# Optimization experiments

Measured on AMD Instinct MI355X. Metric: run time of the kernel, lower is better.

Reference implementation:

```python
import math
import jax
import jax.numpy as jnp
from jax import lax
import numpy as np

D_MODEL = 1024
BATCH = 4
SEQ = 8192
DEPTH = 2

HEAD_DIM = 64
SB_HEADS = 4
MOBA_HEADS = 4
NSA_HEADS = 8
NSA_KV_GROUPS = 2
NSA_HPG = NSA_HEADS // NSA_KV_GROUPS
N_BRANCHES = 3
SB_WIDTH = SB_HEADS * HEAD_DIM
MOBA_WIDTH = MOBA_HEADS * HEAD_DIM
NSA_WIDTH = NSA_HEADS * HEAD_DIM
NSA_KV_WIDTH = NSA_KV_GROUPS * HEAD_DIM
N_IN = 3 * SB_WIDTH + 3 * MOBA_WIDTH + NSA_WIDTH + 6 * NSA_KV_WIDTH + N_BRANCHES * NSA_HEADS + N_BRANCHES * D_MODEL

SB_Q_BLOCK = 128
SPARSE_Q_BLOCK = 64
MOBA_BLOCK = 256
MOBA_TOPK = 3
CMP_BLOCK = 32
CMP_STRIDE = 16
CMP_HIDDEN = 4 * HEAD_DIM
SLC_BLOCK = 64
SLC_TOPN = 16
WINDOW = 512
N_BUCKETS = 32
REL_MAX_DISTANCE = 128
N_BIAS_HEADS = MOBA_HEADS + NSA_HEADS
D_FF = -(-8 * D_MODEL // (3 * 256)) * 256
NORM_EPS = 1e-6
NEG = -1e30
BIG = 1e30
TINY = 1e-30


def rms_norm(x, g):
    xf = x.astype(jnp.float32)
    y = xf * lax.rsqrt(jnp.mean(xf * xf, axis=-1, keepdims=True) + NORM_EPS)
    return (y * g.astype(jnp.float32)).astype(x.dtype)


def masked_softmax(logits, mask):
    l = jnp.where(mask, logits.astype(jnp.float32), NEG)
    p = jnp.where(mask, jnp.exp(l - jnp.max(l, axis=-1, keepdims=True)), 0.0)
    return p / jnp.maximum(jnp.sum(p, axis=-1, keepdims=True), TINY)


def t5_bucket(dist):
    n = jnp.maximum(dist, 0)
    max_exact = N_BUCKETS // 2
    nf = jnp.maximum(n, 1).astype(jnp.float32)
    large = max_exact + (jnp.log(nf / max_exact) / math.log(REL_MAX_DISTANCE / max_exact) * (N_BUCKETS - max_exact)).astype(jnp.int32)
    large = jnp.minimum(large, N_BUCKETS - 1)
    return jnp.where(n < max_exact, n, large)


def to_heads(t, n_heads):
    b, s, _ = t.shape
    return t.reshape(b, s, n_heads, HEAD_DIM).transpose(0, 2, 1, 3)


def from_heads(t):
    b, h, s, d = t.shape
    return t.transpose(0, 2, 1, 3).reshape(b, s, h * d)


def stick_breaking_attention(q, k, v):
    s_len = q.shape[2]
    scale = HEAD_DIM ** -0.5
    outs = []
    for blk in range(s_len // SB_Q_BLOCK):
        q0 = blk * SB_Q_BLOCK
        kl = q0 + SB_Q_BLOCK
        z = jnp.einsum('bhqd,bhkd->bhqk', q[:, :, q0:kl], k[:, :, :kl]).astype(jnp.float32) * scale
        causal = jnp.arange(kl)[None, :] < (q0 + jnp.arange(SB_Q_BLOCK))[:, None]
        log_stay = jnp.where(causal, jax.nn.log_sigmoid(-z), 0.0)
        log_after = lax.cumsum(log_stay, axis=3, reverse=True) - log_stay
        a = jnp.where(causal, jnp.exp(jax.nn.log_sigmoid(z) + log_after), 0.0)
        outs.append(jnp.einsum('bhqk,bhkd->bhqd', a.astype(v.dtype), v[:, :, :kl]))
    return jnp.concatenate(outs, axis=2)


def moba_attention(q, k, v, tbl):
    b, h, s_len, d = q.shape
    qb = SPARSE_Q_BLOCK
    nblk = -(-s_len // MOBA_BLOCK)
    pad = nblk * MOBA_BLOCK - s_len
    kp = jnp.pad(k, ((0, 0), (0, 0), (0, pad), (0, 0)))
    vp = jnp.pad(v, ((0, 0), (0, 0), (0, pad), (0, 0)))
    kb = kp.reshape(b, h, nblk, MOBA_BLOCK, d)
    vb = vp.reshape(b, h, nblk, MOBA_BLOCK, d)
    kmean = jnp.mean(kb.astype(jnp.float32), axis=3).astype(k.dtype)
    topk = min(MOBA_TOPK, nblk)
    scale = HEAD_DIM ** -0.5
    bi = jnp.arange(b)[:, None, None, None]
    hi = jnp.arange(h)[None, :, None, None]
    hb = jnp.arange(h)[None, :, None, None, None]
    in_blk = jnp.arange(MOBA_BLOCK)
    blk_ids = jnp.arange(nblk)

    def chunk(c):
        q0 = c * qb
        tpos = q0 + jnp.arange(qb)
        cur = q0 // MOBA_BLOCK
        qc = lax.dynamic_slice_in_dim(q, q0, qb, axis=2)
        score = jnp.einsum('bhqd,bhnd->bhqn', qc, kmean).astype(jnp.float32)
        score = jnp.where(blk_ids < cur, score, NEG)
        _, idx = lax.top_k(score, topk)
        k_sel = kb[bi, hi, idx]
        v_sel = vb[bi, hi, idx]
        pos_sel = idx[..., None] * MOBA_BLOCK + in_blk
        l_sel = jnp.einsum('bhqd,bhqnkd->bhqnk', qc, k_sel).astype(jnp.float32) * scale
        l_sel = l_sel + tbl[hb, t5_bucket(tpos[:, None, None] - pos_sel)]
        own0 = cur * MOBA_BLOCK
        k_own = lax.dynamic_slice_in_dim(kp, own0, MOBA_BLOCK, axis=2)
        v_own = lax.dynamic_slice_in_dim(vp, own0, MOBA_BLOCK, axis=2)
        dist_own = tpos[:, None] - (own0 + in_blk)[None, :]
        l_own = jnp.einsum('bhqd,bhkd->bhqk', qc, k_own).astype(jnp.float32) * scale + tbl[:, t5_bucket(dist_own)]
        m_sel = jnp.broadcast_to((jnp.arange(topk) < cur)[:, None], (topk, MOBA_BLOCK)).reshape(topk * MOBA_BLOCK)
        mask = jnp.concatenate([jnp.broadcast_to(m_sel, (qb, topk * MOBA_BLOCK)), dist_own >= 0], axis=-1)
        logits = jnp.concatenate([l_sel.reshape(b, h, qb, topk * MOBA_BLOCK), l_own], axis=-1)
        p = masked_softmax(logits, mask)
        p_sel = p[..., :topk * MOBA_BLOCK].reshape(b, h, qb, topk, MOBA_BLOCK).astype(v.dtype)
        p_own = p[..., topk * MOBA_BLOCK:].astype(v.dtype)
        return jnp.einsum('bhqnk,bhqnkd->bhqd', p_sel, v_sel) + jnp.einsum('bhqk,bhkd->bhqd', p_own, v_own)

    o = lax.map(chunk, jnp.arange(s_len // qb))
    return o.transpose(1, 2, 0, 3, 4).reshape(b, h, s_len, d)


def nsa_compress(t, pos, w1, w2):
    b, g, s_len, d = t.shape
    n_cmp = (s_len - CMP_BLOCK) // CMP_STRIDE + 1
    idx = np.arange(n_cmp)[:, None] * CMP_STRIDE + np.arange(CMP_BLOCK)[None, :]
    blocks = (t[:, :, idx] + pos).reshape(b, g, n_cmp, CMP_BLOCK * d)
    return jax.nn.gelu(blocks @ w1) @ w2


def nsa_attention(q, k_cmp, v_cmp, k_slc, v_slc, k_win, v_win, gates, k_cmp_norm, cmp_pos, cmp_w1, cmp_w2, tbl):
    b, g, hpg, s_len, d = q.shape
    qb = SPARSE_Q_BLOCK
    scale = HEAD_DIM ** -0.5
    n_cmp = (s_len - CMP_BLOCK) // CMP_STRIDE + 1
    cmp_start = np.arange(n_cmp) * CMP_STRIDE
    cmp_end = jnp.asarray(cmp_start + CMP_BLOCK - 1)
    kc = rms_norm(nsa_compress(k_cmp, cmp_pos[0], cmp_w1[0], cmp_w2[0]), k_cmp_norm)
    vc = nsa_compress(v_cmp, cmp_pos[1], cmp_w1[1], cmp_w2[1])
    n_slc = s_len // SLC_BLOCK
    slc_start = np.arange(n_slc) * SLC_BLOCK
    overlap = jnp.asarray(((cmp_start[:, None] < slc_start[None, :] + SLC_BLOCK)
                           & (cmp_start[:, None] + CMP_BLOCK > slc_start[None, :])).astype(np.float32))
    n_sel = min(SLC_TOPN, n_slc)
    ks_blk = k_slc.reshape(b, g, n_slc, SLC_BLOCK, d)
    vs_blk = v_slc.reshape(b, g, n_slc, SLC_BLOCK, d)
    kw_pad = jnp.pad(k_win, ((0, 0), (0, 0), (WINDOW, 0), (0, 0)))
    vw_pad = jnp.pad(v_win, ((0, 0), (0, 0), (WINDOW, 0), (0, 0)))
    bi = jnp.arange(b)[:, None, None, None]
    gi = jnp.arange(g)[None, :, None, None]
    gb = jnp.arange(g)[None, :, None, None, None, None]
    hb = jnp.arange(hpg)[None, None, :, None, None, None]
    blk_ids = jnp.arange(n_slc)
    in_blk = jnp.arange(SLC_BLOCK)
    win_off = jnp.arange(qb + WINDOW)

    def chunk(c):
        q0 = c * qb
        tpos = q0 + jnp.arange(qb)
        qc = lax.dynamic_slice_in_dim(q, q0, qb, axis=3)
        dist_c = tpos[:, None] - cmp_end[None, :]
        l_c = jnp.einsum('bghqd,bgnd->bghqn', qc, kc).astype(jnp.float32) * scale + tbl[:, :, t5_bucket(dist_c)]
        p_c = masked_softmax(l_c, dist_c >= 0)
        o_c = jnp.einsum('bghqn,bgnd->bghqd', p_c.astype(vc.dtype), vc)
        imp = jnp.einsum('bghqn,nm->bgqm', p_c, overlap)
        cur = tpos // SLC_BLOCK
        forced = (blk_ids == 0) | (blk_ids == cur[:, None]) | (blk_ids == cur[:, None] - 1)
        score = jnp.where(forced, BIG, imp)
        score = jnp.where(blk_ids <= cur[:, None], score, NEG)
        _, sidx = lax.top_k(score, n_sel)
        k_sel = ks_blk[bi, gi, sidx]
        v_sel = vs_blk[bi, gi, sidx]
        dist_s = tpos[:, None, None] - (sidx[..., None] * SLC_BLOCK + in_blk)
        l_s = jnp.einsum('bghqd,bgqnkd->bghqnk', qc, k_sel).astype(jnp.float32) * scale
        l_s = l_s + tbl[gb, hb, t5_bucket(dist_s)[:, :, None]]
        p_s = masked_softmax(l_s.reshape(b, g, hpg, qb, n_sel * SLC_BLOCK),
                             (dist_s >= 0).reshape(b, g, 1, qb, n_sel * SLC_BLOCK))
        o_s = jnp.einsum('bghqnk,bgqnkd->bghqd', p_s.reshape(b, g, hpg, qb, n_sel, SLC_BLOCK).astype(v_sel.dtype), v_sel)
        kwin = lax.dynamic_slice_in_dim(kw_pad, q0, qb + WINDOW, axis=2)
        vwin = lax.dynamic_slice_in_dim(vw_pad, q0, qb + WINDOW, axis=2)
        pos_w = q0 - WINDOW + win_off
        dist_w = tpos[:, None] - pos_w[None, :]
        m_w = (dist_w >= 0) & (dist_w < WINDOW) & (pos_w >= 0)[None, :]
        l_w = jnp.einsum('bghqd,bgkd->bghqk', qc, kwin).astype(jnp.float32) * scale + tbl[:, :, t5_bucket(dist_w)]
        p_w = masked_softmax(l_w, m_w)
        o_w = jnp.einsum('bghqk,bgkd->bghqd', p_w.astype(vwin.dtype), vwin)
        return o_c, o_s, o_w

    o_c, o_s, o_w = lax.map(chunk, jnp.arange(s_len // qb))

    def unchunk(o):
        return o.transpose(1, 2, 3, 0, 4, 5).reshape(b, g, hpg, s_len, d)

    return gates[0] * unchunk(o_c) + gates[1] * unchunk(o_s) + gates[2] * unchunk(o_w)


def split_points():
    widths = [SB_WIDTH] * 3 + [MOBA_WIDTH] * 3 + [NSA_WIDTH] + [NSA_KV_WIDTH] * 6 + [N_BRANCHES * NSA_HEADS, N_BRANCHES * D_MODEL]
    return [int(p) for p in np.cumsum(widths)[:-1]]


def hybrid_layer(x, rel_bias, attn_norm, w_in, moba_q_norm, moba_k_norm, nsa_q_norm, nsa_k_norm,
                 nsa_cmp_pos, nsa_cmp_w1, nsa_cmp_w2, w_branch, w_out, ffn_norm, w_gate_up, w_down):
    b, s_len, _ = x.shape
    h = rms_norm(x, attn_norm)
    (sb_q, sb_k, sb_v, mb_q, mb_k, mb_v, ns_q, ns_kc, ns_vc, ns_ks, ns_vs, ns_kw, ns_vw,
     ns_gate, br_gate) = jnp.split(h @ w_in, split_points(), axis=-1)
    tbl = rel_bias.T
    o_a = from_heads(stick_breaking_attention(to_heads(sb_q, SB_HEADS), to_heads(sb_k, SB_HEADS), to_heads(sb_v, SB_HEADS)))
    o_b = from_heads(moba_attention(rms_norm(to_heads(mb_q, MOBA_HEADS), moba_q_norm),
# ... rest of the reference not shown
```

## Files before the change

kernel.hip:

```cpp
#include <hip/hip_runtime.h>
#include <hip/hip_cooperative_groups.h>
#include <cstdio>
#include <cstdint>
namespace cg = cooperative_groups;
namespace pg8 {
#define PG8_LAS __attribute__((address_space(3)))
typedef unsigned short bf16_t;
typedef short bf16x8 __attribute__((ext_vector_type(8)));
typedef float f32x4 __attribute__((ext_vector_type(4)));
typedef unsigned u32x4 __attribute__((ext_vector_type(4)));
constexpr int BM = 256, BK = 64, HALF = 128, HTB = HALF * BK * 2  , STAGE_BYTES = 8 * HTB, NXCD = 8, WGM = 8;

__host__ __device__ __forceinline__ int lds_byte(int r, int c) { const int st = (r >> 4) * 2 + (c >> 5), rr = r & 15, cc = c & 31, ob = rr * 64 + cc * 2; return st * 1024 + (ob ^ (((ob >> 9) & 1) << 5)); }
__host__ __device__ __forceinline__ void stage_rc(int b, int& R, int& C) { const int st = b / 1024, sb = b % 1024, swz = sb ^ (((sb >> 9) & 1) << 5); R = (st >> 1) * 16 + swz / 64; C = (st & 1) * 32 + (swz % 64) / 2; }
__host__ __device__ __forceinline__ int perm32(int rho) { const int n = rho >> 4, i = rho & 15; return 8 * (i >> 2) + 4 * n + (i & 3); }

struct Unit { int pm, pn; };
struct Gemm { const bf16_t* A; const bf16_t* Bt; int M, N, K, lda, ldb; };

struct StaticOrder {
    int nM, nN, nwg, G, c;
    __host__ __device__ void init(int M, int N, int G_, int c_) { nM = M / BM; nN = N / BM; nwg = nM * nN; G = G_; c = c_; }
    __host__ __device__ bool next(int i, Unit& u) const {
        const long L = (long)i * G + c; if (L >= nwg) return false;
// ... 136 lines not shown
typedef __bf16 bf16x2_t __attribute__((ext_vector_type(2)));

constexpr int MTOK = 32768, DM = 1024, SEQ = 8192;
constexpr int NIN = 5912, NINP = 6144, DFF = 2816;
constexpr float L2E = 1.4426950408889634f;
constexpr size_t MiB = 1048576;
constexpr size_t WS_CTL = 0, WS_WIN = 1 * MiB, WS_WBR = 13 * MiB, WS_WOUT = 15 * MiB, WS_WGU = 17 * MiB, WS_WDN = 28 * MiB, WS_WC1 = 34 * MiB,
                 WS_SMALL = 36 * MiB, WS_CMPH = 37 * MiB, WS_KC = 45 * MiB, WS_VCT = 45 * MiB + 512 * 1024, WS_NSG = 46 * MiB,
                 WS_H = 49 * MiB  , WS_A = 113 * MiB  ,
                 WS_B = 305 * MiB  , WS_END = 481 * MiB;
constexpr size_t HB_SBQ = 0, HB_SBK = 16, HB_SBVT = 32, HB_MBQ = 48, HB_MBK = 64, HB_MBVT = 80, HB_NSQ = 96, HB_KCR = 128, HB_VCR = 136,
                 HB_KS = 144, HB_VST = 152, HB_KW = 160, HB_VWT = 168;
constexpr int LDS_BYTES = 147456;
constexpr int ATT_BT = 36864, ATT_MISC = 50688, ATT_SEL = 50944, ATT_X = 51968, ATT_OA = 93952;

struct Params { const float* in[16]; float* out; unsigned char* ws; };

__device__ __forceinline__ unsigned pk2(float lo, float hi) { f32x2_t v = {lo, hi}; bf16x2_t b = __builtin_convertvector(v, bf16x2_t); return __builtin_bit_cast(unsigned, b); }
__device__ __forceinline__ float bf2f(unsigned v16) { return __uint_as_float(v16 << 16); }
__device__ __forceinline__ float bflo(unsigned w) { return __uint_as_float(w << 16); }
__device__ __forceinline__ float bfhi(unsigned w) { return __uint_as_float(w & 0xffff0000u); }
__device__ __forceinline__ float wave_sum(float v) { v += __shfl_xor(v, 1); v += __shfl_xor(v, 2); v += __shfl_xor(v, 4); v += __shfl_xor(v, 8); v += __shfl_xor(v, 16); v += __shfl_xor(v, 32); return v; }
__device__ __forceinline__ float wave_max(float v) { v = fmaxf(v, __shfl_xor(v, 1)); v = fmaxf(v, __shfl_xor(v, 2)); v = fmaxf(v, __shfl_xor(v, 4)); v = fmaxf(v, __shfl_xor(v, 8)); v = fmaxf(v, __shfl_xor(v, 16)); v = fmaxf(v, __shfl_xor(v, 32)); return v; }
__device__ __forceinline__ float sigmoidf_(float x) { return __builtin_amdgcn_rcpf(1.0f + __expf(-x)); }
__device__ __forceinline__ float ex2(float x) { return __builtin_amdgcn_exp2f(x); }
__device__ __forceinline__ float lg2(float x) { return __builtin_amdgcn_logf(x); }

template <int MAP> __device__ __forceinline__ int mapcol(int p) {
    const int pn = p >> 8, q = p & 255, bj = q >> 7, wc = (q >> 5) & 3, n = (q >> 4) & 1, fq = (q >> 2) & 3, e = q & 3;
    const int lc = 64 * wc + 32 * bj + 8 * fq + 4 * n + e;
    if (MAP == 3) return p;
    if (MAP == 0) return 256 * pn + lc;
    if (MAP == 1) { if (pn <= 10) return 256 * pn + lc; if (pn == 11) return lc < 24 ? 2816 + lc : -1; return 2840 + 256 * (pn - 12) + lc; }
    const int j = 128 * pn + 32 * wc + 8 * fq + 4 * n + e; return bj ? DFF + j : j;
}

struct EpiRes {
    static constexpr bool PERM = false, AFTER_DRAIN = false;
    const float* res; float* out;
    __device__ __forceinline__ void operator()(const f32x4 (&acc)[2][2][4][2], const pg8::Unit& u, int wr, int wc, int fr_, int fq_) const {
        int fr = fr_, fq = fq_; asm volatile("" : "+v"(fr), "+v"(fq));
#pragma unroll
        for (int ai = 0; ai < 2; ++ai)
#pragma unroll
            for (int m = 0; m < 4; ++m) { const unsigned row = (unsigned)(u.pm * 256 + 128 * ai + 64 * wr + 16 * m + fr);
#pragma unroll
                for (int bj = 0; bj < 2; ++bj)
#pragma unroll
                    for (int n = 0; n < 2; ++n) { const unsigned o = row * 1024u + (unsigned)(u.pn * 256 + 64 * wc + 32 * bj + 8 * fq + 4 * n);
                        const f32x4 r = *(const f32x4*)(res + o); *(f32x4*)(out + o) = r + acc[ai][bj][m][n]; }
                __builtin_amdgcn_sched_barrier(0); }
    }
};
struct EpiSwiglu {
    static constexpr bool PERM = false, AFTER_DRAIN = false;
    bf16_t* act;
    __device__ __forceinline__ void operator()(const f32x4 (&acc)[2][2][4][2], const pg8::Unit& u, int wr, int wc, int fr_, int fq_) const {
        int fr = fr_, fq = fq_; asm volatile("" : "+v"(fr), "+v"(fq));
#pragma unroll
        for (int ai = 0; ai < 2; ++ai)
#pragma unroll
            for (int m = 0; m < 4; ++m) { const unsigned row = (unsigned)(u.pm * 256 + 128 * ai + 64 * wr + 16 * m + fr);
                float v[8];
#pragma unroll
                for (int n = 0; n < 2; ++n)
#pragma unroll
                    for (int e = 0; e < 4; ++e) { const float g = acc[ai][0][m][n][e], up = acc[ai][1][m][n][e]; v[4 * n + e] = g * sigmoidf_(g) * up; }
                u32x4 w; w.x = pk2(v[0], v[1]); w.y = pk2(v[2], v[3]); w.z = pk2(v[4], v[5]); w.w = pk2(v[6], v[7]);
                *(u32x4*)(act + (row * 2816u + (unsigned)(u.pn * 128 + 32 * wc + 8 * fq))) = w; }
    }
};
template <int MODE> struct EpiBranch {
    static constexpr bool PERM = false, AFTER_DRAIN = false;
    const bf16_t* brg; bf16_t* mix; int s;
    __device__ __forceinline__ void operator()(const f32x4 (&acc)[2][2][4][2], const pg8::Unit& u, int wr, int wc, int fr_, int fq_) const {
        int fr = fr_, fq = fq_; asm volatile("" : "+v"(fr), "+v"(fq));
#pragma unroll
        for (int ai = 0; ai < 2; ++ai)
#pragma unroll
            for (int m = 0; m < 4; ++m) { const unsigned row = (unsigned)(u.pm * 256 + 128 * ai + 64 * wr + 16 * m + fr);
#pragma unroll
                for (int bj = 0; bj < 2; ++bj)
#pragma unroll
                    for (int n = 0; n < 2; ++n) { const unsigned c = (unsigned)(u.pn * 256 + 64 * wc + 32 * bj + 8 * fq + 4 * n);
                        const u32x2 g = *(const u32x2*)(brg + (row * 3072u + 1024u * (unsigned)s + c));
                        u32x2 o = {0u, 0u}; if (MODE) o = *(const u32x2*)(mix + (row * 1024u + c));
                        const f32x4 a = acc[ai][bj][m][n];
                        u32x2 w;
                        w.x = pk2(bflo(o.x) + bflo(g.x) * a[0], bfhi(o.x) + bfhi(g.x) * a[1]);
                        w.y = pk2(bflo(o.y) + bflo(g.y) * a[2], bfhi(o.y) + bfhi(g.y) * a[3]);
                        *(u32x2*)(mix + (row * 1024u + c)) = w; }
                __builtin_amdgcn_sched_barrier(0); }
    }
};
struct EpiCmp1 {
    static constexpr bool PERM = false, AFTER_DRAIN = false;
    const float* bias; float* hid;
    __device__ __forceinline__ void operator()(const f32x4 (&acc)[2][2][4][2], const pg8::Unit& u, int wr, int wc, int fr_, int fq_) const {
        int fr = fr_, fq = fq_; asm volatile("" : "+v"(fr), "+v"(fq));
#pragma unroll
        for (int ai = 0; ai < 2; ++ai)
#pragma unroll
            for (int m = 0; m < 4; ++m) { const unsigned row = (unsigned)(u.pm * 256 + 128 * ai + 64 * wr + 16 * m + fr);
#pragma unroll
                for (int bj = 0; bj < 2; ++bj)
#pragma unroll
                    for (int n = 0; n < 2; ++n) { const int c = 64 * wc + 32 * bj + 8 * fq + 4 * n;
                        const f32x4 b = *(const f32x4*)(bias + c); f32x4 x = acc[ai][bj][m][n] + b, y;
#pragma unroll
                        for (int e = 0; e < 4; ++e) { const float t = x[e], z = 0.7978845608028654f * (t + 0.044715f * t * t * t);
                            const float th = 1.0f - 2.0f * __builtin_amdgcn_rcpf(1.0f + __expf(2.0f * z)); y[e] = 0.5f * t * (1.0f + th); }
                        *(f32x4*)(hid + (row * 256u + (unsigned)c)) = y; } }
    }
};
struct EpiStoreF32 {
    static constexpr bool PERM = false, AFTER_DRAIN = false;
    float* hid;
    __device__ __forceinline__ void operator()(const f32x4 (&acc)[2][2][4][2], const pg8::Unit& u, int wr, int wc, int fr_, int fq_) const {
        int fr = fr_, fq = fq_; asm volatile("" : "+v"(fr), "+v"(fq));
#pragma unroll
// ... 34 lines not shown
#pragma unroll
                        for (int n = 0; n < 2; ++n)
#pragma unroll
                            for (int e = 0; e < 4; ++e) v[bj][4 * n + e] = acc[ai][bj][m][n][e];
                    float sc = qs;
                    if (norm) { float ss = 0.f;
#pragma unroll
                        for (int bj = 0; bj < 2; ++bj)
#pragma unroll
                            for (int j = 0; j < 8; ++j) ss += v[bj][j] * v[bj][j];
                        ss += __shfl_xor(ss, 16); ss += __shfl_xor(ss, 32);
                        sc = qs * __builtin_amdgcn_rsqf(ss * (1.0f / 64.0f) + 1e-6f);
#pragma unroll
                        for (int bj = 0; bj < 2; ++bj) { const f32x4 w0 = *(const f32x4*)(nw + 32 * bj + 8 * fq), w1 = *(const f32x4*)(nw + 32 * bj + 8 * fq + 4);
#pragma unroll
                            for (int e = 0; e < 4; ++e) { v[bj][e] *= w0[e]; v[bj][4 + e] *= w1[e]; } } }
                    if (!trans) {
#pragma unroll
                        for (int bj = 0; bj < 2; ++bj) { u32x4 w; w.x = pk2(v[bj][0] * sc, v[bj][1] * sc); w.y = pk2(v[bj][2] * sc, v[bj][3] * sc); w.z = pk2(v[bj][4] * sc, v[bj][5] * sc); w.w = pk2(v[bj][6] * sc, v[bj][7] * sc);
                            *(u32x4*)(base + (unsigned)(((b * H + hh) * SEQ + s) * 64 + 32 * bj + 8 * fq)) = w; }
                    } else {
#pragma unroll
                        for (int bj = 0; bj < 2; ++bj)
#pragma unroll
                            for (int j = 0; j < 8; j += 2) { const unsigned w = pk2(v[bj][j], v[bj][j + 1]); bf16_t* d = base + (unsigned)(((b * H + hh) * 64 + 32 * bj + 8 * fq + j) * SEQ + s);
                                d[0] = (bf16_t)(w & 0xffffu); d[SEQ] = (bf16_t)(w >> 16); }
                    } }
        } else if (t == 11) {
            if (wc == 0 && fq < 3) {
#pragma unroll
                for (int ai = 0; ai < 2; ++ai)
#pragma unroll
                    for (int m = 0; m < 4; ++m) { const unsigned row = (unsigned)(u.pm * 256 + 128 * ai + 64 * wr + 16 * m + fr);
#pragma unroll
                        for (int n = 0; n < 2; ++n) { f32x4 y;
#pragma unroll
                            for (int e = 0; e < 4; ++e) y[e] = sigmoidf_(acc[ai][0][m][n][e]);
                            *(f32x4*)(nsg + (row * 24u + (unsigned)(8 * fq + 4 * n))) = y; } }
            }
        } else {
#pragma unroll
            for (int ai = 0; ai < 2; ++ai)
#pragma unroll
                for (int m = 0; m < 4; ++m) { const unsigned row = (unsigned)(u.pm * 256 + 128 * ai + 64 * wr + 16 * m + fr);
#pragma unroll
                    for (int bj = 0; bj < 2; ++bj) { const f32x4 a0 = acc[ai][bj][m][0], a1 = acc[ai][bj][m][1]; u32x2 w;
                        w.x = gq8(a0[0]) | (gq8(a0[1]) << 8) | (gq8(a0[2]) << 16) | (gq8(a0[3]) << 24);
                        w.y = gq8(a1[0]) | (gq8(a1[1]) << 8) | (gq8(a1[2]) << 16) | (gq8(a1[3]) << 24);
                        *(u32x2*)((unsigned char*)brg + (row * 3072u + (unsigned)((t - 12) * 256 + 64 * wc + 32 * bj + 8 * fq))) = w; } }
        }
    }
};

template <int MAP> __device__ __forceinline__ void prep_w(const float* __restrict__ W, int K, int ldw, bf16_t* __restrict__ Bt, int Np, int ldb, LAS unsigned char* lds, int tid, int bx, int G) {
    const int ntp = Np >> 6, ntiles = ntp * (K >> 6), w = tid >> 6, lane = tid & 63;
    float v[8];
    int tile = bx;
    if (tile < ntiles) { const int tk = tile / ntp, tp = tile - tk * ntp; const int col = mapcol<MAP>(tp * 64 + lane); const float* s = W + (size_t)(tk * 64 + 8 * w) * ldw + (col < 0 ? 0 : col);
#pragma unroll
        for (int i = 0; i < 8; ++i) v[i] = col >= 0 ? s[(size_t)i * ldw] : 0.f; }
    for (; tile < ntiles; tile += G) {
        const int tk = tile / ntp, tp = tile - tk * ntp;
        u32x4 pw; pw.x = pk2(v[0], v[1]); pw.y = pk2(v[2], v[3]); pw.z = pk2(v[4], v[5]); pw.w = pk2(v[6], v[7]);
        *(LAS u32x4*)(lds + lane * 144 + w * 16) = pw;
        __syncthreads();
        const int nx = tile + G;
        if (nx < ntiles) { const int tk2 = nx / ntp, tp2 = nx - tk2 * ntp; const int col = mapcol<MAP>(tp2 * 64 + lane); const float* s = W + (size_t)(tk2 * 64 + 8 * w) * ldw + (col < 0 ? 0 : col);
#pragma unroll
            for (int i = 0; i < 8; ++i) v[i] = col >= 0 ? s[(size_t)i * ldw] : 0.f; }
        { const int p = tid >> 3, pc = tid & 7; const u32x4 o = *(LAS const u32x4*)(lds + p * 144 + pc * 16);
            *(u32x4*)(Bt + (size_t)(tp * 64 + p) * ldb + tk * 64 + pc * 8) = o; }
        __syncthreads();
    }
}
__device__ __forceinline__ void rmsnorm_rows(const float* __restrict__ x, const float* __restrict__ g, bf16_t* __restrict__ h, int gwave, int nwaves, int lane) {
    for (int row = gwave; row < MTOK; row += nwaves) {
        const f32x4* xr = (const f32x4*)(x + (size_t)row * DM); f32x4 v[4]; float ss = 0.f;
#pragma unroll
        for (int i = 0; i < 4; ++i) { v[i] = xr[lane + 64 * i]; ss += v[i][0] * v[i][0] + v[i][1] * v[i][1] + v[i][2] * v[i][2] + v[i][3] * v[i][3]; }
        ss = wave_sum(ss); const float rs = __builtin_amdgcn_rsqf(ss * (1.0f / DM) + 1e-6f);
#pragma unroll
        for (int i = 0; i < 4; ++i) { const f32x4 gv = ((const f32x4*)g)[lane + 64 * i]; u32x2 w; w.x = pk2(v[i][0] * rs * gv[0], v[i][1] * rs * gv[1]); w.y = pk2(v[i][2] * rs * gv[2], v[i][3] * rs * gv[3]);
            *(u32x2*)(h + (size_t)row * DM + (lane + 64 * i) * 4) = w; }
    }
}

#define MFMA32(a, b, c) __builtin_amdgcn_mfma_f32_32x32x16_bf16((a), (b), (c), 0, 0, 0)
__device__ __forceinline__ void stage_ld(const bf16_t* K, const bf16_t* Vt, int ldvt, int key0, int tid, u32x4& rk, u32x4& rv) {
    const int row = tid >> 3, pc = tid & 7;
    rk = *(const u32x4*)(K + (size_t)(key0 + row) * 64 + pc * 8);
    rv = *(const u32x4*)(Vt + (size_t)row * ldvt + key0 + pc * 8);
}
__device__ __forceinline__ void stage_st(LAS unsigned char* lds, int buf, int tid, const u32x4& rk, const u32x4& rv) {
    const int row = tid >> 3, pc = tid & 7; LAS unsigned char* p = lds + buf * 18432 + row * 144 + pc * 16;
    *(LAS u32x4*)p = rk; *(LAS u32x4*)(p + 9216) = rv;
}
__device__ __forceinline__ void load_q(const bf16_t* qrow, int h, bf16x8 (&qf)[4]) {
#pragma unroll
    for (int kk = 0; kk < 4; ++kk) qf[kk] = *(const bf16x8*)(qrow + 16 * kk + 8 * h);
}
__device__ __forceinline__ f32x16 qk_sub(LAS const unsigned char* ks, int sub, const bf16x8 (&qf)[4], int r, int h, float init = 0.f) {
    const int pr = (r & 0x13) | ((r & 4) << 1) | ((r & 8) >> 1);
    LAS const unsigned char* p = ks + (32 * sub + pr) * 144 + h * 16;
    f32x16 st;
#pragma unroll
    for (int i = 0; i < 16; ++i) st[i] = init;
#pragma unroll
    for (int kk = 0; kk < 4; ++kk) { const bf16x8 kf = *(LAS const bf16x8*)(p + kk * 32); st = MFMA32(kf, qf[kk], st); }
    return st;
}
__device__ __forceinline__ void pv_sub(LAS const unsigned char* vs, int sub, const f32x16& p, f32x16 (&ot)[2], int r, int h) {
#pragma unroll
    for (int j = 0; j < 2; ++j) {
        u32x4 w; w.x = pk2(p[8 * j], p[8 * j + 1]); w.y = pk2(p[8 * j + 2], p[8 * j + 3]); w.z = pk2(p[8 * j + 4], p[8 * j + 5]); w.w = pk2(p[8 * j + 6], p[8 * j + 7]);
        const bf16x8 pf = __builtin_bit_cast(bf16x8, w);
#pragma unroll
        for (int mt = 0; mt < 2; ++mt) { const bf16x8 vf = *(LAS const bf16x8*)(vs + (32 * mt + r) * 144 + (32 * sub + 16 * j + 8 * h) * 2); ot[mt] = MFMA32(vf, pf, ot[mt]); }
    }
}
constexpr int BT_N = 288, BT_FAR = 64 + 223;
template <int MODE> __device__ __forceinline__ void soft_sub(f32x16& st, float& lsum, bool lane_valid, int dist0, int dmax, LAS const float* bt) {
    if (MODE == 0) {
// ... 372 lines not shown
            _Pragma("unroll") for (int p2 = 0; p2 < 8; ++p2) { const unsigned tv = tot[rt_][ct_][p2]; \
                tot[rt_][ct_][p2] = pk2(fmaf(gg[2 * p2], seg[rt_][ct_][2 * p2], bflo(tv)), fmaf(gg[2 * p2 + 1], seg[rt_][ct_][2 * p2 + 1], bfhi(tv))); seg[rt_][ct_][2 * p2] = 0.f; seg[rt_][ct_][2 * p2 + 1] = 0.f; } }
        if (segend) { FG_GLD(g0, 0, 0); FG_GLD(g1, 0, 1); }
        FG_COMPUTE(1);
        if (segend) {
            FG_GATE(g0, 0, 0); FG_GLD(g0, 1, 0); FG_ACC(0, 0);
            FG_GATE(g1, 0, 1); FG_GLD(g1, 1, 1); FG_ACC(0, 1);
            FG_GATE(g0, 1, 0); FG_ACC(1, 0);
            FG_GATE(g1, 1, 1); FG_ACC(1, 1);
        }
#undef FG_GLD
#undef FG_GATE
#undef FG_ACC
        fg_st(lds, tid, ra0, rb0);
        FG_BAR();
    }
#undef FG_COMPUTE
#undef FG_BAR
#pragma unroll
    for (int rt = 0; rt < 2; ++rt)
#pragma unroll
        for (int ct = 0; ct < 2; ++ct) { const int tok0 = pm * 256 + 64 * wr + 32 * rt, n0 = pn * 128 + 64 * wc + 32 * ct;
#pragma unroll
            for (int p2 = 0; p2 < 8; ++p2) { const int tr = 8 * (p2 >> 1) + 4 * h + 2 * (p2 & 1); const unsigned tv = tot[rt][ct][p2];
                *(LAS unsigned short*)(patch + tr * 80 + r * 2) = (unsigned short)(tv & 0xffffu); *(LAS unsigned short*)(patch + (tr + 1) * 80 + r * 2) = (unsigned short)(tv >> 16); }
#pragma unroll
            for (int j = 0; j < 2; ++j) { const int p = lane + 64 * j; const u32x4 ov = *(LAS const u32x4*)(patch + (p >> 2) * 80 + (p & 3) * 16);
                *(u32x4*)(mix + ((unsigned)(tok0 + (p >> 2)) * 1024u + (unsigned)(n0 + 8 * (p & 3)))) = ov; } }
}

#define LAUNDER_S(x) asm volatile("" : "+s"(x))
#define GAS __attribute__((address_space(1)))
#define INP(k) ({ int k_ = (k); LAUNDER_S(k_); (const float*)(const GAS float*)P.in[k_]; })
#define POUT ((float*)(GAS float*)P.out)
#define PHASE_BEGIN int L = layer; LAUNDER_S(L); GAS unsigned char* wsg_ = (GAS unsigned char*)P.ws; LAUNDER_S(wsg_); unsigned char* ws = (unsigned char*)wsg_; int G = gridDim.x, bx = blockIdx.x; LAUNDER_S(G); LAUNDER_S(bx); int tid = threadIdx.x; asm volatile("" : "+v"(tid)); const int lane = tid & 63, wave = __builtin_amdgcn_readfirstlane(tid >> 6); (void)lane; (void)wave; (void)G; (void)bx; (void)L; (void)ws;
__global__ void __launch_bounds__(512, 2) hybrid_fwd(Params P) {
    extern __shared__ __attribute__((aligned(16))) unsigned char lds_raw[];
    LAS unsigned char* lds = (LAS unsigned char*)lds_raw;
    cg::grid_group grid = cg::this_grid();
#pragma unroll 1
    for (int layer = 0; layer < 2; ++layer) {
#ifndef REP_A
#define REP_A 1
#endif
#ifndef REP_CD
#define REP_CD 1
#endif
        for (int repa_ = 0; repa_ < REP_A; ++repa_)
        { PHASE_BEGIN
            const int gtid = bx * 512 + tid, gthreads = G * 512, gwave = bx * 8 + wave, nwaves = G * 8;
            prep_w<1>(INP(3) + (size_t)L * DM * NIN, DM, NIN, (bf16_t*)(ws + WS_WIN), NINP, DM, lds, tid, bx, G);
            prep_w<3>(INP(11) + (size_t)L * DM * DM, DM, DM, (bf16_t*)(ws + WS_WBR), DM, DM, lds, tid, bx, G);
            prep_w<0>(INP(12) + (size_t)L * DM * DM, DM, DM, (bf16_t*)(ws + WS_WOUT), DM, DM, lds, tid, bx, G);
            prep_w<2>(INP(14) + (size_t)L * DM * 2 * DFF, DM, 2 * DFF, (bf16_t*)(ws + WS_WGU), 2 * DFF, DM, lds, tid, bx, G);
            prep_w<0>(INP(15) + (size_t)L * DFF * DM, DFF, DM, (bf16_t*)(ws + WS_WDN), DM, DFF, lds, tid, bx, G);
            const float* cw1 = INP(9) + (size_t)L * 2 * 2048 * 256;
            prep_w<0>(cw1, 2048, 256, (bf16_t*)(ws + WS_WC1), 256, 2048, lds, tid, bx, G);
            prep_w<0>(cw1 + 2048 * 256, 2048, 256, (bf16_t*)(ws + WS_WC1) + 256 * 2048, 256, 2048, lds, tid, bx, G);
            rmsnorm_rows(L == 0 ? INP(0) : (const float*)POUT, INP(2) + L * DM, (bf16_t*)(ws + WS_H), gwave, nwaves, lane);
            if (gwave < 512) { const int kv = gwave >> 8, j = gwave & 255; const float* pp = INP(8) + (size_t)L * 2 * 2048 + kv * 2048; const float* ww = cw1 + (size_t)kv * 2048 * 256 + j; float a = 0.f;
#pragma unroll 8
                for (int i = lane; i < 2048; i += 64) a = fmaf(pp[i], ww[(size_t)i * 256], a);
                a = wave_sum(a);
                if (lane == 0) ((float*)(ws + WS_SMALL))[kv * 256 + j] = a; }
            if (bx == 1 && tid < 384) { float* nw = (float*)(ws + WS_SMALL + 2048); const float v = tid < 64 ? (INP(4) + L * 64)[tid] : (tid < 128 ? (INP(5) + L * 64)[tid - 64] : (tid < 192 ? (INP(6) + L * 64)[tid - 128] : (INP(7) + L * 192)[tid - 192])); nw[tid] = v; }
        }
        grid.sync();

        { PHASE_BEGIN
            pg8::Gemm g{(const bf16_t*)(ws + WS_H), (const bf16_t*)(ws + WS_WIN), MTOK, NINP, DM, DM, DM}; pg8::StaticOrder S; S.init(MTOK, NINP, G, bx);
            EpiInproj E{ws, (const float*)(ws + WS_SMALL + 2048)};
#ifndef SKIP_B
            pg8::gemm_phase<EpiInproj, pg8::StaticOrder, true, true>(lds, g, S, E, tid);
#endif
        }
        grid.sync();

        for (int repcd_ = 0; repcd_ < REP_CD; ++repcd_) {
        { PHASE_BEGIN
            if (bx < 128) { const int kv = bx >> 6, ks = (bx >> 4) & 3;
                pg8::Gemm g{(const bf16_t*)(ws + WS_B + (kv ? HB_VCR : HB_KCR) * MiB) + ks * 512, (const bf16_t*)(ws + WS_WC1) + (size_t)kv * 256 * 2048 + ks * 512, 4096, 256, 512, 1024, 2048};
                pg8::StaticOrder S; S.init(4096, 256, G, bx & 15);
                EpiStoreF32 E{(float*)(ws + WS_H) + (size_t)(kv * 4 + ks) * 4096 * 256};
#ifndef SKIP_C
                pg8::gemm_phase<EpiStoreF32, pg8::StaticOrder, true, true>(lds, g, S, E, tid);
#endif
            } else {
                const bf16_t* mbk = (const bf16_t*)(ws + WS_B + HB_MBK * MiB); float* KMEAN = (float*)(ws + WS_SMALL + 4096);
                for (int item = (bx - 128) * 8 + wave; item < 512; item += (G - 128) * 8) { const int bh = item >> 5, n = item & 31;
                    const bf16_t* kp = mbk + ((size_t)bh * SEQ + 256 * n) * 64 + lane; float a = 0.f;
#pragma unroll 8
                    for (int j = 0; j < 256; ++j) a += bf2f(kp[(size_t)j * 64]);
                    KMEAN[(size_t)item * 64 + lane] = a * (1.0f / 256.0f); }
            }
        }
        grid.sync();

        { PHASE_BEGIN
            const int gwave = bx * 8 + wave, nwaves = G * 8;
            const float* cw2 = INP(10) + (size_t)L * 2 * 256 * 64; const float* nkn = INP(7) + L * 192;
            bf16_t* KC = (bf16_t*)(ws + WS_KC); bf16_t* VCT = (bf16_t*)(ws + WS_VCT);
            for (int row = gwave; row < 8192; row += nwaves) { const int kv = row >> 12, rr = row & 4095, bg = rr >> 9, n = rr & 511;
                f32x4 hv = *(const f32x4*)((const float*)(ws + WS_SMALL) + kv * 256 + 4 * lane);
                { const float* pp = (const float*)(ws + WS_H) + ((size_t)(kv * 4) * 4096 + rr) * 256 + 4 * lane;
#pragma unroll
                    for (int ks = 0; ks < 4; ++ks) hv += *(const f32x4*)(pp + (size_t)ks * 4096 * 256);
#pragma unroll
// ... 20 lines not shown
                for (int i = 0; i < 6; ++i) bm = fmaxf(bm, fabsf(rel_bias[lane + 64 * i]));
                gq = wave_max(gq); gk = wave_max(gk); bm = wave_max(bm);
                if (lane == 0) ((LAS float*)misc)[2] = 8.0f * gq * gk + bm; }
            __syncthreads();
            const float shift = ((LAS float*)misc)[2];
            for (int i = tid; i < 12 * BT_N; i += 512) { const int hd = i / BT_N, jx = i - hd * BT_N; const int d = jx - 64;
                float v = -3.0e38f;
                if (d >= 0) { int bk; if (d < 16) bk = d; else if (d >= 128) bk = 31; else { bk = 16 + (int)(__log2f((float)d * (1.0f / 16.0f)) * (16.0f / 3.0f)); bk = bk > 31 ? 31 : bk; }
                    v = (rel_bias[bk * 12 + hd] - shift) * L2E; }
                btab[i] = v; }
            __syncthreads();
#ifndef REP_E
#define REP_E 1
#endif
            for (int rep_ = 0; rep_ < REP_E; ++rep_) {
            unsigned* ctl = (unsigned*)(ws + WS_CTL) + L + 2 * rep_;
            unsigned char* HBUF = ws + WS_B; bf16_t* OMIX = (bf16_t*)(ws + WS_H);
            for (;;) {
                __syncthreads();
                if (tid == 0) misc[0] = atomicAdd(ctl, 1u);
                __syncthreads();
                const int u = (int)misc[0];
                if (u >= 2048) break;
                int tidu = tid; asm volatile("" : "+v"(tidu));
                if (u < 1024) { const int c = 127 - (u >> 3), bg = u & 7;
#ifndef SKIP_NSA
                    nsa_unit(lds, HBUF, (const bf16_t*)(ws + WS_KC), (const bf16_t*)(ws + WS_VCT), (const float*)(ws + WS_NSG), OMIX, bg >> 1, bg & 1, c, tidu);
#endif
                }
                else if (u < 1536) { const int v = u - 1024;
#ifndef SKIP_MOBA
                    moba_unit(lds, HBUF, (const float*)(ws + WS_SMALL + 4096), OMIX, (v & 15) >> 2, v & 3, 31 - (v >> 4), tidu);
#endif
                }
                else { const int v = u - 1536;
#ifndef SKIP_SB
                    sb_unit(lds, HBUF, OMIX, (v & 15) >> 2, v & 3, 31 - (v >> 4), tidu);
#endif
                }
            }
            }
        }
        grid.sync();

        { PHASE_BEGIN
            for (int it = bx; it < 256; it += G)
                for (int i = 0; i < 4; ++i) { int tidu = tid; asm volatile("" : "+v"(tidu));
                    branch_tile(lds, (const bf16_t*)(ws + WS_H), (const bf16_t*)(ws + WS_WBR), (const bf16_t*)(ws + WS_A), (bf16_t*)(ws + WS_B), it >> 1, 4 * (it & 1) + i, tidu); }
        }
        grid.sync();

        { PHASE_BEGIN
            pg8::Gemm g{(const bf16_t*)(ws + WS_B), (const bf16_t*)(ws + WS_WOUT), MTOK, DM, DM, DM, DM}; pg8::StaticOrder S; S.init(MTOK, DM, G, bx);
            EpiRes E{L == 0 ? INP(0) : (const float*)POUT, POUT};
#ifndef SKIP_GJ
            pg8::gemm_phase<EpiRes, pg8::StaticOrder, true, true>(lds, g, S, E, tid);
#endif
        }
        grid.sync();

        { PHASE_BEGIN
            rmsnorm_rows(POUT, INP(13) + L * DM, (bf16_t*)(ws + WS_H), bx * 8 + wave, G * 8, lane); }
        grid.sync();

        { PHASE_BEGIN
            pg8::Gemm g{(const bf16_t*)(ws + WS_H), (const bf16_t*)(ws + WS_WGU), MTOK, 2 * DFF, DM, DM, DM}; pg8::StaticOrder S; S.init(MTOK, 2 * DFF, G, bx); EpiSwiglu E{(bf16_t*)(ws + WS_A)};
#ifndef SKIP_I
            pg8::gemm_phase<EpiSwiglu, pg8::StaticOrder, true, true>(lds, g, S, E, tid);
#endif
        }
        grid.sync();

        { PHASE_BEGIN
            pg8::Gemm g{(const bf16_t*)(ws + WS_A), (const bf16_t*)(ws + WS_WDN), MTOK, DM, DFF, DFF, DFF}; pg8::StaticOrder S; S.init(MTOK, DM, G, bx); EpiRes E{POUT, POUT};
#ifndef SKIP_GJ
            pg8::gemm_phase<EpiRes, pg8::StaticOrder, true, true>(lds, g, S, E, tid);
#endif
        }
        if (layer == 0) grid.sync();
    }
}

extern "C" void kernel_launch(void* const* d_in, const int* in_sizes, int n_in, void* d_out, int out_size, void* d_ws, size_t ws_size, hipStream_t stream) {
    static int grid = 0;
    if (grid == 0) {
        if (n_in != 16 || out_size != MTOK * DM || ws_size < WS_END) { fprintf(stderr, "kernel_launch: unexpected shapes (n_in %d out %d ws %zu, need ws >= %zu)\n", n_in, out_size, ws_size, (size_t)WS_END); grid = -1; return; }
        int dev = 0, cus = 0, per_cu = 0;
        hipGetDevice(&dev); hipDeviceGetAttribute(&cus, hipDeviceAttributeMultiprocessorCount, dev);
        if (hipFuncSetAttribute((const void*)hybrid_fwd, hipFuncAttributeMaxDynamicSharedMemorySize, LDS_BYTES) != hipSuccess) { fprintf(stderr, "kernel_launch: hipFuncSetAttribute failed\n"); grid = -1; return; }
        if (hipOccupancyMaxActiveBlocksPerMultiprocessor(&per_cu, (const void*)hybrid_fwd, 512, LDS_BYTES) != hipSuccess || per_cu < 1) { fprintf(stderr, "kernel_launch: occupancy query gave %d\n", per_cu); per_cu = 1; }
        (void)hipGetLastError();
        grid = cus * 1;
    }
    if (grid < 0) return;
    hipMemsetAsync((char*)d_ws + WS_CTL, 0, 4096, stream);
    Params p{};
    for (int i = 0; i < 16; ++i) p.in[i] = (const float*)d_in[i];
    p.out = (float*)d_out; p.ws = (unsigned char*)d_ws;
    void* args[] = {&p};
    hipError_t e = hipLaunchCooperativeKernel((const void*)hybrid_fwd, dim3(grid), dim3(512), args, LDS_BYTES, stream);
    if (e != hipSuccess) fprintf(stderr, "cooperative launch failed: %s (grid %d)\n", hipGetErrorString(e), grid);
}
```

Before: 4.583 ms.

## Fuse FFN RMSNorm into out-proj epilogue and gate-up weights

The output-projection epilogue now writes the residual sum as bf16 and accumulates per-row sum of squares with atomics. The norm gain is folded into the gate/up weights during weight prep, and the rsqrt scale is applied in the SwiGLU epilogue. This removes the separate rmsnorm phase and one grid-wide sync. The down-projection residual is read back from the bf16 copy rather than fp32, which lowers residual precision. It also adds atomic traffic and requires the sum-of-squares buffer to be zeroed in prep.

```diff
diff --git a/kernel.hip b/kernel.hip
--- a/kernel.hip
+++ b/kernel.hip
@@ -212,20 +212,59 @@
                 __builtin_amdgcn_sched_barrier(0); }
     }
 };
+struct EpiResNormB {
+    static constexpr bool PERM = false, AFTER_DRAIN = false;
+    const float* res; bf16_t* xb; float* ssq;
+    __device__ __forceinline__ void operator()(const f32x4 (&acc)[2][2][4][2], const pg8::Unit& u, int wr, int wc, int fr_, int fq_) const {
+        int fr = fr_, fq = fq_; asm volatile("" : "+v"(fr), "+v"(fq));
+#pragma unroll
+        for (int ai = 0; ai < 2; ++ai)
+#pragma unroll
+            for (int m = 0; m < 4; ++m) { const unsigned row = (unsigned)(u.pm * 256 + 128 * ai + 64 * wr + 16 * m + fr); float ss = 0.f;
+#pragma unroll
+                for (int bj = 0; bj < 2; ++bj) { const unsigned o = row * 1024u + (unsigned)(u.pn * 256 + 64 * wc + 32 * bj + 8 * fq);
+                    const f32x4 r0 = *(const f32x4*)(res + o), r1 = *(const f32x4*)(res + o + 4);
+                    const f32x4 x0 = r0 + acc[ai][bj][m][0], x1 = r1 + acc[ai][bj][m][1];
+                    u32x4 w; w.x = pk2(x0[0], x0[1]); w.y = pk2(x0[2], x0[3]); w.z = pk2(x1[0], x1[1]); w.w = pk2(x1[2], x1[3]);
+                    *(u32x4*)(xb + o) = w;
+                    ss += (x0[0] * x0[0] + x0[1] * x0[1]) + (x0[2] * x0[2] + x0[3] * x0[3]) + (x1[0] * x1[0] + x1[1] * x1[1]) + (x1[2] * x1[2] + x1[3] * x1[3]); }
+                ss += __shfl_xor(ss, 16); ss += __shfl_xor(ss, 32);
+                if (fq == 0) atomicAdd(ssq + row, ss);
+                __builtin_amdgcn_sched_barrier(0); }
+    }
+};
+struct EpiResB {
+    static constexpr bool PERM = false, AFTER_DRAIN = false;
+    const bf16_t* resb; float* out;
+    __device__ __forceinline__ void operator()(const f32x4 (&acc)[2][2][4][2], const pg8::Unit& u, int wr, int wc, int fr_, int fq_) const {
+        int fr = fr_, fq = fq_; asm volatile("" : "+v"(fr), "+v"(fq));
+#pragma unroll
+        for (int ai = 0; ai < 2; ++ai)
+#pragma unroll
+            for (int m = 0; m < 4; ++m) { const unsigned row = (unsigned)(u.pm * 256 + 128 * ai + 64 * wr + 16 * m + fr);
+#pragma unroll
+                for (int bj = 0; bj < 2; ++bj) { const unsigned o = row * 1024u + (unsigned)(u.pn * 256 + 64 * wc + 32 * bj + 8 * fq);
+                    const u32x4 rb = *(const u32x4*)(resb + o); const f32x4 a0 = acc[ai][bj][m][0], a1 = acc[ai][bj][m][1];
+                    f32x4 y0, y1; y0[0] = bflo(rb.x) + a0[0]; y0[1] = bfhi(rb.x) + a0[1]; y0[2] = bflo(rb.y) + a0[2]; y0[3] = bfhi(rb.y) + a0[3];
+                    y1[0] = bflo(rb.z) + a1[0]; y1[1] = bfhi(rb.z) + a1[1]; y1[2] = bflo(rb.w) + a1[2]; y1[3] = bfhi(rb.w) + a1[3];
+                    *(f32x4*)(out + o) = y0; *(f32x4*)(out + o + 4) = y1; }
+                __builtin_amdgcn_sched_barrier(0); }
+    }
+};
 struct EpiSwiglu {
     static constexpr bool PERM = false, AFTER_DRAIN = false;
-    bf16_t* act;
+    bf16_t* act; const float* ssq;
     __device__ __forceinline__ void operator()(const f32x4 (&acc)[2][2][4][2], const pg8::Unit& u, int wr, int wc, int fr_, int fq_) const {
         int fr = fr_, fq = fq_; asm volatile("" : "+v"(fr), "+v"(fq));
 #pragma unroll
         for (int ai = 0; ai < 2; ++ai)
 #pragma unroll
             for (int m = 0; m < 4; ++m) { const unsigned row = (unsigned)(u.pm * 256 + 128 * ai + 64 * wr + 16 * m + fr);
-                float v[8];
+                float v[8]; const float rs = __builtin_amdgcn_rsqf(ssq[row] * (1.0f / DM) + 1e-6f);
 #pragma unroll
                 for (int n = 0; n < 2; ++n)
 #pragma unroll
-                    for (int e = 0; e < 4; ++e) { const float g = acc[ai][0][m][n][e], up = acc[ai][1][m][n][e]; v[4 * n + e] = g * sigmoidf_(g) * up; }
+                    for (int e = 0; e < 4; ++e) { const float g = acc[ai][0][m][n][e] * rs, up = acc[ai][1][m][n][e] * rs; v[4 * n + e] = g * sigmoidf_(g) * up; }
                 u32x4 w; w.x = pk2(v[0], v[1]); w.y = pk2(v[2], v[3]); w.z = pk2(v[4], v[5]); w.w = pk2(v[6], v[7]);
                 *(u32x4*)(act + (row * 2816u + (unsigned)(u.pn * 128 + 32 * wc + 8 * fq))) = w; }
     }
@@ -366,13 +405,13 @@
     }
 };
 
-template <int MAP> __device__ __forceinline__ void prep_w(const float* __restrict__ W, int K, int ldw, bf16_t* __restrict__ Bt, int Np, int ldb, LAS unsigned char* lds, int tid, int bx, int G) {
+template <int MAP> __device__ __forceinline__ void prep_w(const float* __restrict__ W, int K, int ldw, bf16_t* __restrict__ Bt, int Np, int ldb, LAS unsigned char* lds, int tid, int bx, int G, const float* kscale = nullptr) {
     const int ntp = Np >> 6, ntiles = ntp * (K >> 6), w = tid >> 6, lane = tid & 63;
     float v[8];
     int tile = bx;
     if (tile < ntiles) { const int tk = tile / ntp, tp = tile - tk * ntp; const int col = mapcol<MAP>(tp * 64 + lane); const float* s = W + (size_t)(tk * 64 + 8 * w) * ldw + (col < 0 ? 0 : col);
 #pragma unroll
-        for (int i = 0; i < 8; ++i) v[i] = col >= 0 ? s[(size_t)i * ldw] : 0.f; }
+        for (int i = 0; i < 8; ++i) v[i] = col >= 0 ? s[(size_t)i * ldw] * (kscale ? kscale[tk * 64 + 8 * w + i] : 1.0f) : 0.f; }
     for (; tile < ntiles; tile += G) {
         const int tk = tile / ntp, tp = tile - tk * ntp;
         u32x4 pw; pw.x = pk2(v[0], v[1]); pw.y = pk2(v[2], v[3]); pw.z = pk2(v[4], v[5]); pw.w = pk2(v[6], v[7]);
@@ -381,7 +420,7 @@
         const int nx = tile + G;
         if (nx < ntiles) { const int tk2 = nx / ntp, tp2 = nx - tk2 * ntp; const int col = mapcol<MAP>(tp2 * 64 + lane); const float* s = W + (size_t)(tk2 * 64 + 8 * w) * ldw + (col < 0 ? 0 : col);
 #pragma unroll
-            for (int i = 0; i < 8; ++i) v[i] = col >= 0 ? s[(size_t)i * ldw] : 0.f; }
+            for (int i = 0; i < 8; ++i) v[i] = col >= 0 ? s[(size_t)i * ldw] * (kscale ? kscale[tk2 * 64 + 8 * w + i] : 1.0f) : 0.f; }
         { const int p = tid >> 3, pc = tid & 7; const u32x4 o = *(LAS const u32x4*)(lds + p * 144 + pc * 16);
             *(u32x4*)(Bt + (size_t)(tp * 64 + p) * ldb + tk * 64 + pc * 8) = o; }
         __syncthreads();
@@ -860,7 +899,8 @@
             prep_w<1>(INP(3) + (size_t)L * DM * NIN, DM, NIN, (bf16_t*)(ws + WS_WIN), NINP, DM, lds, tid, bx, G);
             prep_w<3>(INP(11) + (size_t)L * DM * DM, DM, DM, (bf16_t*)(ws + WS_WBR), DM, DM, lds, tid, bx, G);
             prep_w<0>(INP(12) + (size_t)L * DM * DM, DM, DM, (bf16_t*)(ws + WS_WOUT), DM, DM, lds, tid, bx, G);
-            prep_w<2>(INP(14) + (size_t)L * DM * 2 * DFF, DM, 2 * DFF, (bf16_t*)(ws + WS_WGU), 2 * DFF, DM, lds, tid, bx, G);
+            prep_w<2>(INP(14) + (size_t)L * DM * 2 * DFF, DM, 2 * DFF, (bf16_t*)(ws + WS_WGU), 2 * DFF, DM, lds, tid, bx, G, INP(13) + L * DM);
+            for (int i = gtid; i < MTOK; i += gthreads) ((float*)(ws + WS_SMALL + 262144))[i] = 0.f;
             prep_w<0>(INP(15) + (size_t)L * DFF * DM, DFF, DM, (bf16_t*)(ws + WS_WDN), DM, DFF, lds, tid, bx, G);
             const float* cw1 = INP(9) + (size_t)L * 2 * 2048 * 256;
             prep_w<0>(cw1, 2048, 256, (bf16_t*)(ws + WS_WC1), 256, 2048, lds, tid, bx, G);
@@ -987,19 +1027,15 @@
 
         { PHASE_BEGIN
             pg8::Gemm g{(const bf16_t*)(ws + WS_B), (const bf16_t*)(ws + WS_WOUT), MTOK, DM, DM, DM, DM}; pg8::StaticOrder S; S.init(MTOK, DM, G, bx);
-            EpiRes E{L == 0 ? INP(0) : (const float*)POUT, POUT};
+            EpiResNormB E{L == 0 ? INP(0) : (const float*)POUT, (bf16_t*)(ws + WS_H), (float*)(ws + WS_SMALL + 262144)};
 #ifndef SKIP_GJ
-            pg8::gemm_phase<EpiRes, pg8::StaticOrder, true, true>(lds, g, S, E, tid);
+            pg8::gemm_phase<EpiResNormB, pg8::StaticOrder, true, true>(lds, g, S, E, tid);
 #endif
         }
         grid.sync();
 
         { PHASE_BEGIN
-            rmsnorm_rows(POUT, INP(13) + L * DM, (bf16_t*)(ws + WS_H), bx * 8 + wave, G * 8, lane); }
-        grid.sync();
-
-        { PHASE_BEGIN
-            pg8::Gemm g{(const bf16_t*)(ws + WS_H), (const bf16_t*)(ws + WS_WGU), MTOK, 2 * DFF, DM, DM, DM}; pg8::StaticOrder S; S.init(MTOK, 2 * DFF, G, bx); EpiSwiglu E{(bf16_t*)(ws + WS_A)};
+            pg8::Gemm g{(const bf16_t*)(ws + WS_H), (const bf16_t*)(ws + WS_WGU), MTOK, 2 * DFF, DM, DM, DM}; pg8::StaticOrder S; S.init(MTOK, 2 * DFF, G, bx); EpiSwiglu E{(bf16_t*)(ws + WS_A), (const float*)(ws + WS_SMALL + 262144)};
 #ifndef SKIP_I
             pg8::gemm_phase<EpiSwiglu, pg8::StaticOrder, true, true>(lds, g, S, E, tid);
 #endif
@@ -1007,9 +1043,9 @@
         grid.sync();
 
         { PHASE_BEGIN
-            pg8::Gemm g{(const bf16_t*)(ws + WS_A), (const bf16_t*)(ws + WS_WDN), MTOK, DM, DFF, DFF, DFF}; pg8::StaticOrder S; S.init(MTOK, DM, G, bx); EpiRes E{POUT, POUT};
+            pg8::Gemm g{(const bf16_t*)(ws + WS_A), (const bf16_t*)(ws + WS_WDN), MTOK, DM, DFF, DFF, DFF}; pg8::StaticOrder S; S.init(MTOK, DM, G, bx); EpiResB E{(const bf16_t*)(ws + WS_H), POUT};
 #ifndef SKIP_GJ
-            pg8::gemm_phase<EpiRes, pg8::StaticOrder, true, true>(lds, g, S, E, tid);
+            pg8::gemm_phase<EpiResB, pg8::StaticOrder, true, true>(lds, g, S, E, tid);
 #endif
         }
         if (layer == 0) grid.sync();
```

New measurement: 4.499 ms. No clear change (-1.8%).
